# Optimization experiments

Hardware: AMD Instinct MI355X
Metric: run time of the kernel (lower is better)

## Reference

```python
"""Hybrid bidirectional encoder layer (DeepNorm post-LN, adaLN conditioning) applied to two request groups with shared weights.

Inputs:
  x_prompt (BATCH, SEQ, D_MODEL), x_sample (DEC_BATCH, DEC_SEQ, D_MODEL)
  c_prompt (BATCH, D_MODEL),      c_sample (DEC_BATCH, D_MODEL)
  per-layer weights stacked on a leading DEPTH axis.
Outputs: (y_prompt (BATCH, SEQ, D_MODEL), y_sample (DEC_BATCH, DEC_SEQ, D_MODEL)).

Per layer:
  mixer sub-layer: h = LN(x)*(1+scale)+shift; one combined input projection -> [q|k|v|lru_x|lru_y|gate_attn|gate_lru];
    branch A: differential attention (rotary on q1,q2,k1,k2), branch B: centred width-4 depthwise conv + forward and
    backward RG-LRU scans summed, times GeLU(lru_y); each branch projected to D_MODEL, merged by per-channel sigmoid gates,
    one output projection; x <- LN(alpha*x + gate*mix).
  ffn sub-layer: SwiGLU with adaLN modulation; x <- LN(alpha*x + gate*ffn).
"""
import math
import jax, jax.numpy as jnp
from jax import lax

D_MODEL = 1024
BATCH = 8
SEQ = 4096
DEPTH = 1
DEC_BATCH = 32
DEC_SEQ = 2048

N_HEADS = 8
HEAD_DIM = 64
V_DIM = 2 * HEAD_DIM
QK_WIDTH = 2 * N_HEADS * HEAD_DIM
ATTN_WIDTH = N_HEADS * V_DIM
ROPE_THETA = 10000.0
Q_BLOCK = 128
RMS_EPS = 1e-5
LRU_WIDTH = 1024
LRU_BLOCKS = 16
LRU_BLOCK = LRU_WIDTH // LRU_BLOCKS
LRU_C = 8.0
CONV_WIDTH = 4
CONV_LEFT = 2
GATE_WIDTH = D_MODEL
IN_WIDTH = 2 * QK_WIDTH + ATTN_WIDTH + 2 * LRU_WIDTH + 2 * GATE_WIDTH
IN_SPLITS = [QK_WIDTH, 2 * QK_WIDTH, 2 * QK_WIDTH + ATTN_WIDTH,
             2 * QK_WIDTH + ATTN_WIDTH + LRU_WIDTH,
             2 * QK_WIDTH + ATTN_WIDTH + 2 * LRU_WIDTH,
             2 * QK_WIDTH + ATTN_WIDTH + 2 * LRU_WIDTH + GATE_WIDTH]
D_FF = ((8 * D_MODEL + 3 * 256 - 1) // (3 * 256)) * 256
ALPHA = (2.0 * DEPTH) ** 0.25
BETA = (8.0 * DEPTH) ** -0.25
LN_EPS = 1e-5


def layer_norm(x, g=None, b=None):
    xf = x.astype(jnp.float32)
    mu = jnp.mean(xf, axis=-1, keepdims=True)
    var = jnp.mean(jnp.square(xf - mu), axis=-1, keepdims=True)
    y = (xf - mu) * lax.rsqrt(var + LN_EPS)
    if g is not None:
        y = y * g.astype(jnp.float32) + b.astype(jnp.float32)
    return y.astype(x.dtype)


def rope_tables(seq):
    inv = 1.0 / (ROPE_THETA ** (jnp.arange(0, HEAD_DIM, 2, dtype=jnp.float32) / HEAD_DIM))
    ang = jnp.arange(seq, dtype=jnp.float32)[:, None] * inv[None, :]
    return jnp.cos(ang), jnp.sin(ang)


def apply_rope(t, cos, sin):
    tf = t.astype(jnp.float32)
    t1, t2 = jnp.split(tf, 2, axis=-1)
    c = cos[:, None, :]
    s = sin[:, None, :]
    return jnp.concatenate([t1 * c - t2 * s, t2 * c + t1 * s], axis=-1).astype(t.dtype)


def diff_attention(q, k, v, lam, lambda_init, subln_g):
    B, S = q.shape[0], q.shape[1]
    q = q.reshape(B, S, N_HEADS, 2, HEAD_DIM) * (HEAD_DIM ** -0.5)
    k = k.reshape(B, S, N_HEADS, 2, HEAD_DIM)
    nblk = S // Q_BLOCK
    qb = q.reshape(B, nblk, Q_BLOCK, N_HEADS, 2, HEAD_DIM).transpose(1, 0, 2, 3, 4, 5)

    def block(qi):
        s = jnp.einsum('bqhcd,bkhcd->bhcqk', qi, k).astype(jnp.float32)
        p = jax.nn.softmax(s, axis=-1)
        w = p[:, :, 0] - lam * p[:, :, 1]
        return jnp.einsum('bhqk,bkhe->bqhe', w.astype(v.dtype), v)

    o = lax.map(block, qb)
    o = o.transpose(1, 0, 2, 3, 4).reshape(B, S, N_HEADS, V_DIM)
    of = o.astype(jnp.float32)
    of = of * lax.rsqrt(jnp.mean(jnp.square(of), axis=-1, keepdims=True) + RMS_EPS)
    of = of * subln_g.astype(jnp.float32) * (1.0 - lambda_init)
    return of.reshape(B, S, ATTN_WIDTH).astype(v.dtype)


def centred_dwconv(x, w, b):
    S = x.shape[1]
    xp = jnp.pad(x, ((0, 0), (CONV_LEFT, CONV_WIDTH - 1 - CONV_LEFT), (0, 0)))
    y = b
    for tap in range(CONV_WIDTH):
        y = y + w[tap] * xp[:, tap:tap + S]
    return y


def block_diag(x, w, b):
    B, S = x.shape[0], x.shape[1]
    xb = x.reshape(B, S, LRU_BLOCKS, LRU_BLOCK)
    return jnp.einsum('bsnd,nde->bsne', xb, w).reshape(B, S, LRU_WIDTH) + b


def rg_lru(x, w_gates, b_gates, lam, reverse):
    r = jax.nn.sigmoid(block_diag(x, w_gates[0], b_gates[0]).astype(jnp.float32))
    i = jax.nn.sigmoid(block_diag(x, w_gates[1], b_gates[1]).astype(jnp.float32))
    log_a = -LRU_C * r * jax.nn.softplus(-lam.astype(jnp.float32))
    a = jnp.exp(log_a)
    drive = jnp.sqrt(-jnp.expm1(2.0 * log_a)) * (i * x.astype(jnp.float32))

    def combine(left, right):
        a1, b1 = left
        a2, b2 = right
        return a1 * a2, a2 * b1 + b2

    _, h = lax.associative_scan(combine, (a, drive), axis=1, reverse=reverse)
    return h


def encoder_layer(x, c, cos, sin, lambda_init, w_ada, b_ada, w_in, lambda_q1, lambda_k1, lambda_q2,
                  lambda_k2, subln_g, conv_w, conv_b, w_lru_gates, b_lru_gates, lru_lambda,
                  w_attn_branch, w_lru_branch, w_out, ln1_g, ln1_b, w_ffn_in, w_ffn_out, ln2_g, ln2_b):
    B, S = x.shape[0], x.shape[1]
    mod = jax.nn.silu(c) @ w_ada + b_ada
    sh1, sc1, g1, sh2, sc2, g2 = [m[:, None, :] for m in jnp.split(mod, 6, axis=-1)]

    h = layer_norm(x) * (1.0 + sc1) + sh1
    proj = h @ w_in
    q, k, v, xr, yr, ga, gl = jnp.split(proj, IN_SPLITS, axis=-1)
    q = apply_rope(q.reshape(B, S, 2 * N_HEADS, HEAD_DIM), cos, sin)
    k = apply_rope(k.reshape(B, S, 2 * N_HEADS, HEAD_DIM), cos, sin)
    v = v.reshape(B, S, N_HEADS, V_DIM)
    lam = (jnp.exp(jnp.sum(lambda_q1.astype(jnp.float32) * lambda_k1.astype(jnp.float32)))
           - jnp.exp(jnp.sum(lambda_q2.astype(jnp.float32) * lambda_k2.astype(jnp.float32)))
           + lambda_init)
    attn = diff_attention(q, k, v, lam, lambda_init, subln_g)

    xc = centred_dwconv(xr, conv_w, conv_b)
    rec = (rg_lru(xc, w_lru_gates[0], b_lru_gates[0], lru_lambda[0], False)
           + rg_lru(xc, w_lru_gates[1], b_lru_gates[1], lru_lambda[1], True))
    rec = (rec.astype(x.dtype) * jax.nn.gelu(yr))

    merged = jax.nn.sigmoid(ga) * (attn @ w_attn_branch) + jax.nn.sigmoid(gl) * (rec @ w_lru_branch)
    x = layer_norm(ALPHA * x + g1 * (merged @ w_out), ln1_g, ln1_b)

    h = layer_norm(x) * (1.0 + sc2) + sh2
    gate, up = jnp.split(h @ w_ffn_in, 2, axis=-1)
    f = (jax.nn.silu(gate) * up) @ w_ffn_out
    x = layer_norm(ALPHA * x + g2 * f, ln2_g, ln2_b)
    return x


def run_trunk(x, c, w_ada, b_ada, w_in, lambda_q1, lambda_k1, lambda_q2, lambda_k2, subln_g,
              conv_w, conv_b, w_lru_gates, b_lru_gates, lru_lambda, w_attn_branch, w_lru_branch,
              w_out, ln1_g, ln1_b, w_ffn_in, w_ffn_out, ln2_g, ln2_b):
    cos, sin = rope_tables(x.shape[1])
    for l in range(DEPTH):
        lambda_init = 0.8 - 0.6 * math.exp(-0.3 * l)
        x = encoder_layer(x, c, cos, sin, lambda_init, w_ada[l], b_ada[l], w_in[l], lambda_q1[l],
                          lambda_k1[l], lambda_q2[l], lambda_k2[l], subln_g[l], conv_w[l], conv_b[l],
                          w_lru_gates[l], b_lru_gates[l], lru_lambda[l], w_attn_branch[l],
                          w_lru_branch[l], w_out[l], ln1_g[l], ln1_b[l], w_ffn_in[l], w_ffn_out[l],
                          ln2_g[l], ln2_b[l])
    return x


def setup_inputs(seed: int = 0) -> dict:
    key = jax.random.key(seed)
    ks = jax.random.split(key, 32)
    f32 = jnp.float32
    nrm = lambda k, shape, s: jax.random.normal(k, shape, f32) * s
    u = jax.random.uniform(ks[20], (DEPTH, 2, LRU_WIDTH), f32, minval=0.9, maxval=0.999)
    a = u ** (1.0 / LRU_C)
    lru_lambda = jnp.log(a) - jnp.log1p(-a)
    return {
        'x_prompt': nrm(ks[0], (BATCH, SEQ, D_MODEL), 1.0),
        'x_sample': nrm(ks[1], (DEC_BATCH, DEC_SEQ, D_MODEL), 1.0),
        'c_prompt': nrm(ks[2], (BATCH, D_MODEL), 1.0),
        'c_sample': nrm(ks[3], (DEC_BATCH, D_MODEL), 1.0),
        'w_ada': nrm(ks[4], (DEPTH, D_MODEL, 6 * D_MODEL), D_MODEL ** -0.5 * 0.5),
        'b_ada': nrm(ks[5], (DEPTH, 6 * D_MODEL), 0.02),
        'w_in': nrm(ks[6], (DEPTH, D_MODEL, IN_WIDTH), D_MODEL ** -0.5),
        'lambda_q1': nrm(ks[7], (DEPTH, HEAD_DIM), 0.1),
        'lambda_k1': nrm(ks[8], (DEPTH, HEAD_DIM), 0.1),
        'lambda_q2': nrm(ks[9], (DEPTH, HEAD_DIM), 0.1),
        'lambda_k2': nrm(ks[10], (DEPTH, HEAD_DIM), 0.1),
        'subln_g': 1.0 + nrm(ks[11], (DEPTH, V_DIM), 0.02),
        'conv_w': nrm(ks[12], (DEPTH, CONV_WIDTH, LRU_WIDTH), CONV_WIDTH ** -0.5),
        'conv_b': nrm(ks[13], (DEPTH, LRU_WIDTH), 0.02),
        'w_lru_gates': nrm(ks[14], (DEPTH, 2, 2, LRU_BLOCKS, LRU_BLOCK, LRU_BLOCK), LRU_BLOCK ** -0.5),
        'b_lru_gates': nrm(ks[15], (DEPTH, 2, 2, LRU_WIDTH), 0.02),
        'lru_lambda': lru_lambda,
        'w_attn_branch': nrm(ks[16], (DEPTH, ATTN_WIDTH, D_MODEL), ATTN_WIDTH ** -0.5),
        'w_lru_branch': nrm(ks[17], (DEPTH, LRU_WIDTH, D_MODEL), LRU_WIDTH ** -0.5),
        'w_out': nrm(ks[18], (DEPTH, D_MODEL, D_MODEL), D_MODEL ** -0.5 * BETA),
        'ln1_g': 1.0 + nrm(ks[19], (DEPTH, D_MODEL), 0.02),
        'ln1_b': nrm(ks[21], (DEPTH, D_MODEL), 0.02),
        'w_ffn_in': nrm(ks[22], (DEPTH, D_MODEL, 2 * D_FF), D_MODEL ** -0.5),
        'w_ffn_out': nrm(ks[23], (DEPTH, D_FF, D_MODEL), D_FF ** -0.5 * BETA),
        'ln2_g': 1.0 + nrm(ks[24], (DEPTH, D_MODEL), 0.02),
        'ln2_b': nrm(ks[25], (DEPTH, D_MODEL), 0.02),
    }


def reference(x_prompt, x_sample, c_prompt, c_sample, w_ada, b_ada, w_in, lambda_q1, lambda_k1,
              lambda_q2, lambda_k2, subln_g, conv_w, conv_b, w_lru_gates, b_lru_gates, lru_lambda,
              w_attn_branch, w_lru_branch, w_out, ln1_g, ln1_b, w_ffn_in, w_ffn_out, ln2_g, ln2_b):
    y_prompt = run_trunk(x_prompt, c_prompt, w_ada, b_ada, w_in, lambda_q1, lambda_k1, lambda_q2,
                         lambda_k2, subln_g, conv_w, conv_b, w_lru_gates, b_lru_gates, lru_lambda,
                         w_attn_branch, w_lru_branch, w_out, ln1_g, ln1_b, w_ffn_in, w_ffn_out,
                         ln2_g, ln2_b)
    y_sample = run_trunk(x_sample, c_sample, w_ada, b_ada, w_in, lambda_q1, lambda_k1, lambda_q2,
                         lambda_k2, subln_g, conv_w, conv_b, w_lru_gates, b_lru_gates, lru_lambda,
                         w_attn_branch, w_lru_branch, w_out, ln1_g, ln1_b, w_ffn_in, w_ffn_out,
                         ln2_g, ln2_b)
    return (y_prompt, y_sample)
```

## Files before the change

kernel.hip:

```cpp
#include <hip/hip_runtime.h>
#include <hip/hip_cooperative_groups.h>
#include <cstdio>
#include <cstdint>
namespace cg = cooperative_groups;

#ifndef PH_MASK
#define PH_MASK 0x1FFF
#endif
#define PHON(k) ((PH_MASK >> (k)) & 1)
#ifndef MK_MULTI
#define MK_MULTI 0
#endif

#define LAS __attribute__((address_space(3)))
typedef unsigned short bf16_t;
typedef short bf16x8 __attribute__((ext_vector_type(8)));
typedef short s16x4 __attribute__((ext_vector_type(4)));
typedef float f32x2 __attribute__((ext_vector_type(2)));
typedef float f32x4 __attribute__((ext_vector_type(4)));
typedef float f32x16 __attribute__((ext_vector_type(16)));
typedef unsigned u32x2 __attribute__((ext_vector_type(2)));
typedef unsigned u32x4 __attribute__((ext_vector_type(4)));

constexpr int DM = 1024, INW = 7168, DFF = 2816;
constexpr int M_P = 8 * 4096, M_S = 32 * 2048, M_ALL = M_P + M_S;
constexpr int CH = 32768, NCHUNK = 3;
constexpr int NMODROWS = 40;
constexpr float ALPHA = 1.189207115002721f;
constexpr float LN_EPS = 1e-5f;
constexpr float LOG2E = 1.4426950408889634f;

constexpr size_t MiB = 1u << 20;
constexpr size_t WS_WIN = 0, WS_WAB = 14 * MiB, WS_WLB = 16 * MiB, WS_WOUT = 18 * MiB, WS_WFI = 20 * MiB, WS_WFO = 31 * MiB, WS_WG = 37 * MiB;
constexpr size_t WS_MODP = 38 * MiB, WS_ROPE = 42 * MiB, WS_MISC = 43 * MiB, WS_AGG = 44 * MiB, WS_MOD = 52 * MiB;
constexpr size_t WS_H = 64 * MiB, WS_ATTN = 128 * MiB, WS_REC = 192 * MiB, WS_MRG = 256 * MiB, WS_X1 = 320 * MiB, WS_PROJ = 448 * MiB, WS_END = 896 * MiB;

constexpr int LDS_BYTES = 155648;

__device__ __forceinline__ unsigned cvt_pk_bf16(float lo, float hi) { unsigned r; asm volatile("v_cvt_pk_bf16_f32 %0, %1, %2" : "=v"(r) : "v"(lo), "v"(hi)); return r; }
__device__ __forceinline__ unsigned f2bf(float f) { unsigned u = __builtin_bit_cast(unsigned, f); return (u + 0x7fffu + ((u >> 16) & 1u)) >> 16; }
__device__ __forceinline__ float bf2f(unsigned short h) { return __uint_as_float((unsigned)h << 16); }
__device__ __forceinline__ float bflo(unsigned w) { return __uint_as_float(w << 16); }
__device__ __forceinline__ float bfhi(unsigned w) { return __uint_as_float(w & 0xffff0000u); }
__device__ __forceinline__ float fast_exp(float x) { return __builtin_amdgcn_exp2f(x * LOG2E); }
__device__ __forceinline__ float sigmoidf_(float x) { return __builtin_amdgcn_rcpf(1.0f + fast_exp(-x)); }
__device__ __forceinline__ float wave_sum(float v) {
#pragma unroll
    for (int o = 1; o < 64; o <<= 1) v += __shfl_xor(v, o);
    return v;
}
__device__ __forceinline__ int batch_of_row(int grow) { return grow < M_P ? (grow >> 12) : 8 + ((grow - M_P) >> 11); }

// ... 415 lines not shown
            for (int d0 = 0; d0 < 4; ++d0) Ow[(long)orow * DM + d0 * 32 + r32] = (bf16_t)f2bf(o[d0][r] * ss[r] * gsc[d0]); }
    }
    __syncthreads();
#undef SLOAD
#undef SWRITE
#undef SWAIT
#undef RESC
}
#undef SBAR
}

template <bool APPLY>
__device__ __forceinline__ void lru_phase(LAS unsigned char* lds, int vcu, int G, int wave, int lane,
                                          const bf16_t* __restrict__ PROJ, bf16_t* __restrict__ REC, const bf16_t* __restrict__ WG,
                                          const float* __restrict__ conv_w, const float* __restrict__ conv_b, const float* __restrict__ b_gates,
                                          const float* __restrict__ lru_lam, f32x2* __restrict__ AGG, int S) {
    const int r32 = lane & 31, hi = lane >> 5;
    LAS unsigned char* T = lds + wave * 19456; LAS unsigned char* Y = T + 9792;
    constexpr int ntc = CH / 64, ntask = ntc * 16;
    const int ncs = S / 64;
    for (int task = vcu * 8 + wave; task < ntask; task += G * 8) {
        const int n = task & 15, tc = task >> 4, t0 = tc * 64, cs = tc % ncs, s0 = cs * 64;
#pragma unroll
        for (int i = 0; i < 9; ++i) { const int rr = (lane >> 3) + 8 * i;
            if (rr < 68) { const int sp = s0 - 2 + rr; u32x4 v = (u32x4){0u, 0u, 0u, 0u};
                if (sp >= 0 && sp < S) v = *(const u32x4*)(PROJ + (size_t)(t0 - 2 + rr) * INW + 3072 + n * 64 + (lane & 7) * 8);
                *(LAS u32x4*)(T + rr * 144 + (lane & 7) * 16) = v; } }
        if (APPLY) {
#pragma unroll
            for (int i = 0; i < 8; ++i) { const int rr = (lane >> 3) + 8 * i;
                const u32x4 v = *(const u32x4*)(PROJ + (size_t)(t0 + rr) * INW + 4096 + n * 64 + (lane & 7) * 8);
// ... 40 lines not shown
                asm volatile("" ::: "memory");
#pragma unroll
                for (int ks = 0; ks < 4; ++ks) {
                    const bf16x8 br = *(const bf16x8*)(wrp + 16 * ks), bi = *(const bf16x8*)(wip + 16 * ks);
#pragma unroll
                    for (int ti = 0; ti < 2; ++ti) {
                        const bf16x8 af = *(const LAS bf16x8*)(T + (r32 + 32 * ti) * 144 + (16 * ks + 8 * hi) * 2);
                        pr[ti] = __builtin_amdgcn_mfma_f32_32x32x16_bf16(af, br, pr[ti], 0, 0, 0);
                        pi[ti] = __builtin_amdgcn_mfma_f32_32x32x16_bf16(af, bi, pi[ti], 0, 0, 0);
                    }
                }
                const float bias_r = b_gates[(dir * 2 + 0) * 1024 + ch], bias_i = b_gates[(dir * 2 + 1) * 1024 + ch];
                const float lamv = lru_lam[dir * 1024 + ch];
                const float z = fast_exp(-lamv);
                const float sp = (z < 0.05f) ? z * (1.0f + z * (-0.5f + z * (0.33333333f + z * (-0.25f + z * 0.2f)))) : __logf(1.0f + z);
                const float cdir = -8.0f * sp;
#pragma unroll
                for (int ti = 0; ti < 2; ++ti)
#pragma unroll
                    for (int r = 0; r < 16; ++r) {
                        const float rg = sigmoidf_(pr[ti][r] + bias_r), ig = sigmoidf_(pi[ti][r] + bias_i);
                        const float la = cdir * rg, a = fast_exp(la), y = 2.0f * la;
                        const float omp = -y * (1.0f + y * (0.5f + y * (0.16666667f + y * (0.041666668f + y * (0.0083333338f + y * 0.0013888889f)))));
                        const float om = (y > -0.3f) ? omp : (1.0f - a * a);
                        const float xv = bf2f(*(const LAS unsigned short*)(T + (32 * ti + (r & 3) + 8 * (r >> 2) + 4 * hi) * 144 + e * 2));
                        pr[ti][r] = a; pi[ti][r] = __builtin_amdgcn_sqrtf(om) * ig * xv;
                    }
#pragma unroll
                for (int ti = 0; ti < 2; ++ti)
#pragma unroll
                    for (int q = 0; q < 4; ++q) {
                        if (dir == 0) {
#pragma unroll
                            for (int k = 1; k < 4; ++k) { const int ix = 4 * q + k; pi[ti][ix] = fmaf(pr[ti][ix], pi[ti][ix - 1], pi[ti][ix]); pr[ti][ix] = pr[ti][ix] * pr[ti][ix - 1]; }
                        } else {
#pragma unroll
                            for (int k = 2; k >= 0; --k) { const int ix = 4 * q + k; pi[ti][ix] = fmaf(pr[ti][ix], pi[ti][ix + 1], pi[ti][ix]); pr[ti][ix] = pr[ti][ix] * pr[ti][ix + 1]; }
                        }
                    }
                float h = 0.f;
                if (APPLY) {
                    if (dir == 0) { const f32x2* ap = AGG + ((size_t)(0 * ntc + (tc - cs))) * 1024 + ch;
                        for (int c2 = 0; c2 < cs; ++c2) { const f32x2 ab = ap[(size_t)c2 * 1024]; h = fmaf(ab.x, h, ab.y); } }
                    else { const f32x2* ap = AGG + ((size_t)(1 * ntc + (tc - cs))) * 1024 + ch;
                        for (int c2 = ncs - 1; c2 > cs; --c2) { const f32x2 ab = ap[(size_t)c2 * 1024]; h = fmaf(ab.x, h, ab.y); } }
                }
                float hin[8]; float pa = 1.f;
#pragma unroll
                for (int gg = 0; gg < 16; ++gg) {
                    const int g = (dir == 0) ? gg : 15 - gg, j = g >> 1, ti = j >> 2, q = j & 3, cix = (dir == 0) ? 4 * q + 3 : 4 * q;
                    const bool own = ((g & 1) == hi);
                    const float Pc = pr[ti][cix], Lc = pi[ti][cix];
                    const float ho = fmaf(Pc, h, Lc);
                    const float ot = __shfl_xor(ho, 32);
                    if ((g & 1) == ((dir == 0) ? 0 : 1)) hin[j] = h;
                    hin[j] = own ? h : hin[j];
                    h = own ? ho : ot;
                    if ((g & 1) == 0) pa *= Pc;
                }
                if (APPLY) {
#pragma unroll
// ... 37 lines not shown
template <int MODE>
__device__ __forceinline__ void transpose_item(const float* __restrict__ W, int K, int N, bf16_t* __restrict__ WT, LAS float* scr, int item, int lane) {
    const int nblk = N / 32, kb = item / nblk, nb = item % nblk, k0 = 64 * kb, n0 = 32 * nb;
    const int scol = sigma_col<MODE>(n0 + (lane & 31));
#pragma unroll 8
    for (int i = 0; i < 32; ++i) { const int kk = 2 * i + (lane >> 5); scr[kk * 33 + (lane & 31)] = W[(size_t)(k0 + kk) * N + scol]; }
    asm volatile("s_waitcnt lgkmcnt(0)" ::: "memory");
    const int c = lane & 7;
#pragma unroll
    for (int j = 0; j < 4; ++j) { const int nn = (lane >> 3) + 8 * j; const LAS float* s = scr + (8 * c) * 33 + nn;
        u32x4 o; o.x = f2bf(s[0 * 33]) | (f2bf(s[1 * 33]) << 16); o.y = f2bf(s[2 * 33]) | (f2bf(s[3 * 33]) << 16); o.z = f2bf(s[4 * 33]) | (f2bf(s[5 * 33]) << 16); o.w = f2bf(s[6 * 33]) | (f2bf(s[7 * 33]) << 16);
        *(u32x4*)(WT + (size_t)(n0 + nn) * K + k0 + 8 * c) = o; }
    asm volatile("s_waitcnt lgkmcnt(0)" ::: "memory");
}

struct KArgs { const float* in[26]; float* out; unsigned char* ws; int ph_lo, ph_hi; };
constexpr int NPHASE = 2 + NCHUNK * 10;

__global__ void __launch_bounds__(512, 2) mk_fwd(KArgs a) {
    extern __shared__ __attribute__((aligned(16))) unsigned char lds[];
    cg::grid_group grid = cg::this_grid();
    const int G = gridDim.x, bx = blockIdx.x;
    const int vcu = (G % 8 == 0) ? (bx % 8) * (G / 8) + bx / 8 : bx;
    const int NGW = G * 8;
    LAS unsigned char* ldsl = (LAS unsigned char*)lds;

    for (int ph = a.ph_lo; ph < a.ph_hi; ++ph) {
        size_t zoff = 0; asm volatile("" : "+s"(zoff));
        unsigned char* ws = a.ws + zoff;
        int tid = threadIdx.x; asm volatile("" : "+v"(tid));
        const int lane = tid & 63, wave = __builtin_amdgcn_readfirstlane(tid >> 6), gw = vcu * 8 + wave;
        bf16_t* Win_t = (bf16_t*)(ws + WS_WIN); bf16_t* Wab_t = (bf16_t*)(ws + WS_WAB); bf16_t* Wlb_t = (bf16_t*)(ws + WS_WLB); bf16_t* Wout_t = (bf16_t*)(ws + WS_WOUT);
        bf16_t* Wfi_t = (bf16_t*)(ws + WS_WFI); bf16_t* Wfo_t = (bf16_t*)(ws + WS_WFO); bf16_t* WG = (bf16_t*)(ws + WS_WG);
        float* MODP = (float*)(ws + WS_MODP); float* MOD = (float*)(ws + WS_MOD); float* ROPE = (float*)(ws + WS_ROPE); float* MISC = (float*)(ws + WS_MISC);
        f32x2* AGG = (f32x2*)(ws + WS_AGG);
        bf16_t* Hb = (bf16_t*)(ws + WS_H); bf16_t* ATTN = (bf16_t*)(ws + WS_ATTN); bf16_t* REC = (bf16_t*)(ws + WS_REC); bf16_t* MRG = (bf16_t*)(ws + WS_MRG);
        float* X1 = (float*)(ws + WS_X1); bf16_t* PROJ = (bf16_t*)(ws + WS_PROJ); bf16_t* ACT = (bf16_t*)(ws + WS_PROJ);
        const int kk = (ph >= 2) ? (ph - 2) % 10 : -1, chunk = (ph >= 2) ? (ph - 2) / 10 : 0;
        if (ph > a.ph_lo && !(kk == 0 && chunk > 0)) grid.sync();
        const int row0 = chunk * CH, S = (chunk == 0) ? 4096 : 2048, b0 = batch_of_row(row0);
        const float* xin = (chunk == 0) ? a.in[0] : a.in[1] + (size_t)(row0 - M_P) * DM;
        float* outc = a.out + (size_t)row0 * DM;

        if (ph == 0 && PHON(10)) {
            LAS float* scr = (LAS float*)(ldsl + wave * 16384);
            constexpr int I_IN = (DM / 64) * (INW / 32), I_SQ = (DM / 64) * (DM / 32), I_FI = (DM / 64) * (2 * DFF / 32), I_FO = (DFF / 64) * (DM / 32), I_G = 64 * 2;
            constexpr int NITEMS = I_IN + 3 * I_SQ + I_FI + I_FO + I_G;
            for (int it = gw; it < NITEMS; it += NGW) {
                int r = it;
                if (r < I_IN) { transpose_item<1>(a.in[6], DM, INW, Win_t, scr, r, lane); continue; } r -= I_IN;
                if (r < I_SQ) { transpose_item<0>(a.in[17], DM, DM, Wab_t, scr, r, lane); continue; } r -= I_SQ;
                if (r < I_SQ) { transpose_item<0>(a.in[18], DM, DM, Wlb_t, scr, r, lane); continue; } r -= I_SQ;
                if (r < I_SQ) { transpose_item<0>(a.in[19], DM, DM, Wout_t, scr, r, lane); continue; } r -= I_SQ;
                if (r < I_FI) { transpose_item<2>(a.in[22], DM, 2 * DFF, Wfi_t, scr, r, lane); continue; } r -= I_FI;
                if (r < I_FO) { transpose_item<0>(a.in[23], DFF, DM, Wfo_t, scr, r, lane); continue; } r -= I_FO;
                { const int mat = r >> 1; transpose_item<0>(a.in[14] + (size_t)mat * 4096, 64, 64, WG + (size_t)mat * 4096, scr, r & 1, lane); }
            }
            for (int idx = gw * 64 + lane; idx < 4096 * 32; idx += NGW * 64) {
                const int pos = idx >> 5, i = idx & 31;
// ... 15 lines not shown
                for (int kb = 0; kb < 4; ++kb) {
                    const int kbase = kq * 256 + kb * 64;
                    float sil[8];
#pragma unroll
                    for (int r = 0; r < 8; ++r) { const int row = rg * 8 + r; const float cv = (row < 8) ? a.in[2][row * DM + kbase + lane] : a.in[3][(row - 8) * DM + kbase + lane]; sil[r] = cv * sigmoidf_(cv); }
#pragma unroll 8
                    for (int j = 0; j < 64; ++j) {
                        const float w = a.in[4][(size_t)(kbase + j) * 6144 + col];
#pragma unroll
                        for (int r = 0; r < 8; ++r) accm[r] = fmaf(__int_as_float(__builtin_amdgcn_readlane(__float_as_int(sil[r]), j)), w, accm[r]);
                    }
                }
#pragma unroll
                for (int r = 0; r < 8; ++r) MODP[((size_t)kq * NMODROWS + rg * 8 + r) * 6144 + col] = accm[r];
            }
        } else if (ph == 1 && PHON(11)) {
            for (int idx = gw * 64 + lane; idx < NMODROWS * 6144; idx += NGW * 64) {
                const int col = idx % 6144;
                MOD[idx] = a.in[5][col] + ((MODP[idx] + MODP[(size_t)NMODROWS * 6144 + idx]) + (MODP[(size_t)2 * NMODROWS * 6144 + idx] + MODP[(size_t)3 * NMODROWS * 6144 + idx]));
            }
        } else if (kk == 0 && PHON(0)) {
            for (int row = gw; row < CH; row += NGW) {
                const int b = batch_of_row(row0 + row);
                const f32x4* xr = (const f32x4*)(xin + (size_t)row * DM) + lane;
                f32x4 v[4]; float s = 0.f;
#pragma unroll
                for (int j = 0; j < 4; ++j) { v[j] = xr[64 * j]; s += (v[j].x + v[j].y) + (v[j].z + v[j].w); }
                const float mean = wave_sum(s) * (1.f / DM); float s2 = 0.f;
#pragma unroll
                for (int j = 0; j < 4; ++j) { v[j] = v[j] - mean; s2 += (v[j].x * v[j].x + v[j].y * v[j].y) + (v[j].z * v[j].z + v[j].w * v[j].w); }
                const float rstd = __builtin_amdgcn_rsqf(wave_sum(s2) * (1.f / DM) + LN_EPS);
                const f32x4* shp = (const f32x4*)(MOD + (size_t)b * 6144) + lane; const f32x4* scp = (const f32x4*)(MOD + (size_t)b * 6144 + 1024) + lane;
                u32x2* o8 = (u32x2*)(Hb + (size_t)row * DM) + lane;
#pragma unroll
                for (int j = 0; j < 4; ++j) { const f32x4 sc = scp[64 * j], sh = shp[64 * j]; const f32x4 y = v[j] * rstd * (sc + 1.0f) + sh;
                    u32x2 w; w.x = cvt_pk_bf16(y.x, y.y); w.y = cvt_pk_bf16(y.z, y.w); o8[64 * j] = w; }
            }
        } else if (kk == 1 && PHON(1)) {
            pg8::Gemm g{Hb, Win_t, nullptr, nullptr, CH, INW, DM}; pg8::StaticOrder so; so.init(CH, INW, G, bx);
            pg8::EpiProj E{PROJ, (const f32x4*)ROPE, S};
            pg8::gemm_phase<pg8::EpiProj, false>(ldsl, g, so, E);
        } else if (kk == 2 && PHON(2)) {
            const float lam = MISC[0];
            const int nqb = S / 128, nunits = (CH / S) * 8 * nqb;
            for (int i = 0;; ++i) {
                const int unit = i * G + vcu; if (unit >= nunits) break;
                const int bh = unit / nqb, qb = unit % nqb, b = bh >> 3, h = bh & 7;
                const size_t rowbase = (size_t)b * S;
                att::attn_unit(PROJ + (rowbase + (size_t)qb * 128) * INW + h * 128, PROJ + rowbase * INW + 1024 + h * 128, PROJ + rowbase * INW + 2048 + h * 128,
                               ATTN + (rowbase + (size_t)qb * 128) * DM + h * 128, S, (char*)lds, lam, a.in[11]);
            }
            __syncthreads();
            if (PHON(12)) lru_phase<false>(ldsl, vcu, G, wave, lane, PROJ, REC, WG, a.in[12], a.in[13], a.in[15], a.in[16], AGG, S);
        } else if (kk == 3 && PHON(3)) {
            lru_phase<true>(ldsl, vcu, G, wave, lane, PROJ, REC, WG, a.in[12], a.in[13], a.in[15], a.in[16], AGG, S);
        } else if (kk == 4 && PHON(4)) {
            pg8::Gemm g{ATTN, Wab_t, REC, Wlb_t, CH, DM, DM}; pg8::StaticOrder so; so.init(CH, DM, G, bx);
            pg8::EpiMerge E{MRG, PROJ};
            pg8::gemm_phase<pg8::EpiMerge, true>(ldsl, g, so, E);
        } else if (kk == 5 && PHON(5)) {
            pg8::Gemm g{MRG, Wout_t, nullptr, nullptr, CH, DM, DM}; pg8::StaticOrder so; so.init(CH, DM, G, bx);
            pg8::EpiRes E{xin, outc, MOD + 2048, S, b0};
            pg8::gemm_phase<pg8::EpiRes, false>(ldsl, g, so, E);
        } else if (kk == 6 && PHON(6)) {
            for (int row = gw; row < CH; row += NGW) {
                const int b = batch_of_row(row0 + row);
                const f32x4* yr = (const f32x4*)(outc + (size_t)row * DM) + lane;
                f32x4 v[4]; float s = 0.f;
#pragma unroll
                for (int j = 0; j < 4; ++j) { v[j] = yr[64 * j]; s += (v[j].x + v[j].y) + (v[j].z + v[j].w); }
                float mean = wave_sum(s) * (1.f / DM); float s2 = 0.f;
#pragma unroll
                for (int j = 0; j < 4; ++j) { v[j] = v[j] - mean; s2 += (v[j].x * v[j].x + v[j].y * v[j].y) + (v[j].z * v[j].z + v[j].w * v[j].w); }
                float rstd = __builtin_amdgcn_rsqf(wave_sum(s2) * (1.f / DM) + LN_EPS);
                f32x4* x1p = (f32x4*)(X1 + (size_t)row * DM) + lane;
                s = 0.f;
#pragma unroll
                for (int j = 0; j < 4; ++j) { const f32x4 gg = ((const f32x4*)a.in[20])[lane + 64 * j], bb = ((const f32x4*)a.in[21])[lane + 64 * j];
                    v[j] = v[j] * rstd * gg + bb; x1p[64 * j] = v[j]; s += (v[j].x + v[j].y) + (v[j].z + v[j].w); }
                mean = wave_sum(s) * (1.f / DM); s2 = 0.f;
#pragma unroll
                for (int j = 0; j < 4; ++j) { v[j] = v[j] - mean; s2 += (v[j].x * v[j].x + v[j].y * v[j].y) + (v[j].z * v[j].z + v[j].w * v[j].w); }
                rstd = __builtin_amdgcn_rsqf(wave_sum(s2) * (1.f / DM) + LN_EPS);
                const f32x4* shp = (const f32x4*)(MOD + (size_t)b * 6144 + 3072) + lane; const f32x4* scp = (const f32x4*)(MOD + (size_t)b * 6144 + 4096) + lane;
                u32x2* o8 = (u32x2*)(Hb + (size_t)row * DM) + lane;
#pragma unroll
                for (int j = 0; j < 4; ++j) { const f32x4 sc = scp[64 * j], sh = shp[64 * j]; const f32x4 y = v[j] * rstd * (sc + 1.0f) + sh;
                    u32x2 w; w.x = cvt_pk_bf16(y.x, y.y); w.y = cvt_pk_bf16(y.z, y.w); o8[64 * j] = w; }
            }
        } else if (kk == 7 && PHON(7)) {
            pg8::Gemm g{Hb, Wfi_t, nullptr, nullptr, CH, 2 * DFF, DM}; pg8::StaticOrder so; so.init(CH, 2 * DFF, G, bx);
            pg8::EpiSwiGLU E{ACT};
            pg8::gemm_phase<pg8::EpiSwiGLU, false>(ldsl, g, so, E);
        } else if (kk == 8 && PHON(8)) {
            pg8::Gemm g{ACT, Wfo_t, nullptr, nullptr, CH, DM, DFF}; pg8::StaticOrder so; so.init(CH, DM, G, bx);
            pg8::EpiRes E{X1, outc, MOD + 5120, S, b0};
            pg8::gemm_phase<pg8::EpiRes, false>(ldsl, g, so, E);
        } else if (kk == 9 && PHON(9)) {
            for (int row = gw; row < CH; row += NGW) {
                f32x4* yr = (f32x4*)(outc + (size_t)row * DM) + lane;
                f32x4 v[4]; float s = 0.f;
#pragma unroll
                for (int j = 0; j < 4; ++j) { v[j] = yr[64 * j]; s += (v[j].x + v[j].y) + (v[j].z + v[j].w); }
                const float mean = wave_sum(s) * (1.f / DM); float s2 = 0.f;
#pragma unroll
                for (int j = 0; j < 4; ++j) { v[j] = v[j] - mean; s2 += (v[j].x * v[j].x + v[j].y * v[j].y) + (v[j].z * v[j].z + v[j].w * v[j].w); }
                const float rstd = __builtin_amdgcn_rsqf(wave_sum(s2) * (1.f / DM) + LN_EPS);
#pragma unroll
                for (int j = 0; j < 4; ++j) { const f32x4 gg = ((const f32x4*)a.in[24])[lane + 64 * j], bb = ((const f32x4*)a.in[25])[lane + 64 * j];
                    yr[64 * j] = v[j] * rstd * gg + bb; }
            }
        }
    }
}

extern "C" void kernel_launch(void* const* d_in, const int* in_sizes, int n_in, void* d_out, int out_size, void* d_ws, size_t ws_size, hipStream_t stream) {
    static int grid = 0;
    if (grid == 0) {
        if (n_in != 26 || out_size != M_ALL * DM || ws_size < WS_END) { fprintf(stderr, "kernel_launch: unexpected shapes n_in %d out %d ws %zu (need %zu)\n", n_in, out_size, ws_size, (size_t)WS_END); grid = -1; return; }
        int dev = 0, cus = 0, per_cu = 0;
        hipGetDevice(&dev); hipDeviceGetAttribute(&cus, hipDeviceAttributeMultiprocessorCount, dev);
        if (hipFuncSetAttribute((const void*)mk_fwd, hipFuncAttributeMaxDynamicSharedMemorySize, LDS_BYTES) != hipSuccess) { fprintf(stderr, "kernel_launch: hipFuncSetAttribute failed\n"); grid = -1; return; }
        hipOccupancyMaxActiveBlocksPerMultiprocessor(&per_cu, (const void*)mk_fwd, 512, LDS_BYTES);
        (void)hipGetLastError();
        if (per_cu < 1) fprintf(stderr, "kernel_launch: occupancy query says %d blocks/CU\n", per_cu);
// ... 16 lines not shown
```

Baseline: 8.398 ms.

## Add hierarchical XCD barrier, precompute LRU carries, reorder phases, unroll LN rows

Replaces most grid.sync calls with a custom two-level barrier: blocks first synchronise within their XCD, then one block per XCD synchronises across XCDs, with a spin timeout. The LRU scan now splits into a chunk-summary pass, a separate carry-prefix pass fused into the attention phase, and an apply pass that reads one precomputed carry instead of walking all earlier chunk aggregates. The RG-LRU gate math drops the small-argument polynomial for 1-a^2 in favour of fmaf, and the LayerNorm phases process two rows per wave. The carry pass adds a phase and barrier, and the simpler 1-a^2 form may lose accuracy when a is near 1.

```diff
diff --git a/kernel.hip b/kernel.hip
--- a/kernel.hip
+++ b/kernel.hip
@@ -5,9 +5,12 @@
 namespace cg = cooperative_groups;
 
 #ifndef PH_MASK
-#define PH_MASK 0x1FFF
+#define PH_MASK 0xFFFF
 #endif
 #define PHON(k) ((PH_MASK >> (k)) & 1)
+#ifndef REP_MASK
+#define REP_MASK 0
+#endif
 #ifndef MK_MULTI
 #define MK_MULTI 0
 #endif
@@ -33,9 +36,10 @@
 constexpr size_t MiB = 1u << 20;
 constexpr size_t WS_WIN = 0, WS_WAB = 14 * MiB, WS_WLB = 16 * MiB, WS_WOUT = 18 * MiB, WS_WFI = 20 * MiB, WS_WFO = 31 * MiB, WS_WG = 37 * MiB;
 constexpr size_t WS_MODP = 38 * MiB, WS_ROPE = 42 * MiB, WS_MISC = 43 * MiB, WS_AGG = 44 * MiB, WS_MOD = 52 * MiB;
+constexpr size_t WS_CARRY = 56 * MiB, WS_BAR = 60 * MiB;
 constexpr size_t WS_H = 64 * MiB, WS_ATTN = 128 * MiB, WS_REC = 192 * MiB, WS_MRG = 256 * MiB, WS_X1 = 320 * MiB, WS_PROJ = 448 * MiB, WS_END = 896 * MiB;
 
-constexpr int LDS_BYTES = 155648;
+constexpr int LDS_BYTES = 155648 + 64, LDS_ST_OFF = 155648;
 
 __device__ __forceinline__ unsigned cvt_pk_bf16(float lo, float hi) { unsigned r; asm volatile("v_cvt_pk_bf16_f32 %0, %1, %2" : "=v"(r) : "v"(lo), "v"(hi)); return r; }
 __device__ __forceinline__ unsigned f2bf(float f) { unsigned u = __builtin_bit_cast(unsigned, f); return (u + 0x7fffu + ((u >> 16) & 1u)) >> 16; }
@@ -481,7 +485,7 @@
 __device__ __forceinline__ void lru_phase(LAS unsigned char* lds, int vcu, int G, int wave, int lane,
                                           const bf16_t* __restrict__ PROJ, bf16_t* __restrict__ REC, const bf16_t* __restrict__ WG,
                                           const float* __restrict__ conv_w, const float* __restrict__ conv_b, const float* __restrict__ b_gates,
-                                          const float* __restrict__ lru_lam, f32x2* __restrict__ AGG, int S) {
+                                          const float* __restrict__ lru_lam, f32x2* __restrict__ AGG, const float* __restrict__ CARRY, int S) {
     const int r32 = lane & 31, hi = lane >> 5;
     LAS unsigned char* T = lds + wave * 19456; LAS unsigned char* Y = T + 9792;
     constexpr int ntc = CH / 64, ntask = ntc * 16;
@@ -552,15 +556,14 @@
                 const float lamv = lru_lam[dir * 1024 + ch];
                 const float z = fast_exp(-lamv);
                 const float sp = (z < 0.05f) ? z * (1.0f + z * (-0.5f + z * (0.33333333f + z * (-0.25f + z * 0.2f)))) : __logf(1.0f + z);
-                const float cdir = -8.0f * sp;
+                const float cdl2 = -8.0f * sp * LOG2E;
 #pragma unroll
                 for (int ti = 0; ti < 2; ++ti)
 #pragma unroll
                     for (int r = 0; r < 16; ++r) {
                         const float rg = sigmoidf_(pr[ti][r] + bias_r), ig = sigmoidf_(pi[ti][r] + bias_i);
-                        const float la = cdir * rg, a = fast_exp(la), y = 2.0f * la;
-                        const float omp = -y * (1.0f + y * (0.5f + y * (0.16666667f + y * (0.041666668f + y * (0.0083333338f + y * 0.0013888889f)))));
-                        const float om = (y > -0.3f) ? omp : (1.0f - a * a);
+                        const float a = __builtin_amdgcn_exp2f(cdl2 * rg);
+                        const float om = fmaf(-a, a, 1.0f);
                         const float xv = bf2f(*(const LAS unsigned short*)(T + (32 * ti + (r & 3) + 8 * (r >> 2) + 4 * hi) * 144 + e * 2));
                         pr[ti][r] = a; pi[ti][r] = __builtin_amdgcn_sqrtf(om) * ig * xv;
                     }
@@ -577,12 +580,7 @@
                         }
                     }
                 float h = 0.f;
-                if (APPLY) {
-                    if (dir == 0) { const f32x2* ap = AGG + ((size_t)(0 * ntc + (tc - cs))) * 1024 + ch;
-                        for (int c2 = 0; c2 < cs; ++c2) { const f32x2 ab = ap[(size_t)c2 * 1024]; h = fmaf(ab.x, h, ab.y); } }
-                    else { const f32x2* ap = AGG + ((size_t)(1 * ntc + (tc - cs))) * 1024 + ch;
-                        for (int c2 = ncs - 1; c2 > cs; --c2) { const f32x2 ab = ap[(size_t)c2 * 1024]; h = fmaf(ab.x, h, ab.y); } }
-                }
+                if (APPLY) h = CARRY[((size_t)(dir * ntc + tc)) * 1024 + ch];
                 float hin[8]; float pa = 1.f;
 #pragma unroll
                 for (int gg = 0; gg < 16; ++gg) {
@@ -650,8 +648,77 @@
     asm volatile("s_waitcnt lgkmcnt(0)" ::: "memory");
 }
 
+#define XB_TMO      128
+#define XB_XCNT(j)  (256  + 64 * (j))
+#define XB_XSUB(j)  (1280 + 64 * (j))
+#define XB_XGEN(j)  (2304 + 64 * (j))
+#define XB_TOP      3328
+#define XB_TOPGEN   3392
+#define XCD_BAR_WORDS 3456
+#define XB_SPIN_CAP (1u << 18)
+
+__device__ __forceinline__ unsigned xb_ld(unsigned* p)              { return __hip_atomic_load(p, __ATOMIC_RELAXED, __HIP_MEMORY_SCOPE_AGENT); }
+__device__ __forceinline__ unsigned xb_add(unsigned* p, unsigned v) { return __hip_atomic_fetch_add(p, v, __ATOMIC_RELAXED, __HIP_MEMORY_SCOPE_AGENT); }
+__device__ __forceinline__ unsigned xb_xcc_id() { return (unsigned)__builtin_amdgcn_s_getreg((3 << 11) | 20) & 0xFu; }
+#define XB_SPIN(cond, bar) do { unsigned _sp = 0; while (cond) { __builtin_amdgcn_s_sleep(1); \
+    if ((++_sp & 255u) == 0u) { if (xb_ld(&(bar)[XB_TMO])) break; if (_sp > XB_SPIN_CAP) { atomicAdd(&(bar)[XB_TMO], 1u); break; } } } } while (0)
+
+struct XcdBarrier {
+    unsigned* bar; unsigned x;
+    volatile LAS unsigned* st;
+};
+
+__device__ __forceinline__ XcdBarrier xcd_barrier_post(unsigned* bar, volatile LAS unsigned* st) {
+    XcdBarrier b; b.bar = bar; b.x = xb_xcc_id(); b.st = st;
+    if (threadIdx.x == 0) (void)xb_add(&bar[XB_XCNT(b.x)], 1u);
+    return b;
+}
+__device__ __forceinline__ void xcd_barrier_complete(unsigned* bar, unsigned x, unsigned& nloc, unsigned& nx) {
+    const unsigned G = gridDim.x * gridDim.y * gridDim.z;
+    unsigned sum, cnt, mine, sp = 0u;
+    for (;;) {
+        sum = 0u; cnt = 0u; mine = 0u;
+#pragma unroll
+        for (unsigned j = 0; j < 16; ++j) { const unsigned c = xb_ld(&bar[XB_XCNT(j)]); sum += c; cnt += (c > 0u) ? 1u : 0u; mine = (j == x) ? c : mine; }
+        if (sum == G) break;
+        __builtin_amdgcn_s_sleep(1);
+        if ((++sp & 255u) == 0u) { if (xb_ld(&bar[XB_TMO])) break; if (sp > XB_SPIN_CAP) { atomicAdd(&bar[XB_TMO], 1u); break; } }
+    }
+    nloc = mine > 0u ? mine : 1u; nx = cnt > 0u ? cnt : 1u;
+}
+
+__device__ __forceinline__ void xcd_barrier(const XcdBarrier& b) {
+    asm volatile("s_waitcnt vmcnt(0)" ::: "memory");
+    __syncthreads();
+    if (threadIdx.x == 0) {
+        unsigned* bar = b.bar;
+        __builtin_amdgcn_s_waitcnt(0);
+        unsigned nloc = b.st[0], nx = b.st[1];
+        if (nloc == 0u) { xcd_barrier_complete(bar, b.x, nloc, nx); b.st[0] = nloc; b.st[1] = nx; }
+        const unsigned old = xb_add(&bar[XB_XSUB(b.x)], 1u);
+        const unsigned gen = old / nloc;
+        if (old + 1u == (gen + 1u) * nloc) {
+            __builtin_amdgcn_fence(__ATOMIC_RELEASE, "agent");
+            asm volatile("s_waitcnt vmcnt(0)" ::: "memory");
+            const unsigned og = xb_add(&bar[XB_TOP], 1u);
+            const unsigned tg = og / nx;
+            if (og + 1u == (tg + 1u) * nx) xb_add(&bar[XB_TOPGEN], 1u);
+            else XB_SPIN(xb_ld(&bar[XB_TOPGEN]) == tg, bar);
+            __builtin_amdgcn_fence(__ATOMIC_ACQUIRE, "agent");
+            xb_add(&bar[XB_XGEN(b.x)], 1u);
+            asm volatile("s_waitcnt vmcnt(0)" ::: "memory");
+        } else {
+            XB_SPIN(xb_ld(&bar[XB_XGEN(b.x)]) == gen, bar);
+            __builtin_amdgcn_fence(__ATOMIC_ACQUIRE, "agent");
+            asm volatile("s_waitcnt vmcnt(0)" ::: "memory");
+        }
+    }
+    __syncthreads();
+}
+
 struct KArgs { const float* in[26]; float* out; unsigned char* ws; int ph_lo, ph_hi; };
-constexpr int NPHASE = 2 + NCHUNK * 10;
+constexpr int NPP = 11;
+constexpr int NPHASE = 2 + NCHUNK * NPP;
 
 __global__ void __launch_bounds__(512, 2) mk_fwd(KArgs a) {
     extern __shared__ __attribute__((aligned(16))) unsigned char lds[];
@@ -660,8 +727,17 @@
     const int vcu = (G % 8 == 0) ? (bx % 8) * (G / 8) + bx / 8 : bx;
     const int NGW = G * 8;
     LAS unsigned char* ldsl = (LAS unsigned char*)lds;
-
-    for (int ph = a.ph_lo; ph < a.ph_hi; ++ph) {
+    volatile LAS unsigned* xst = (volatile LAS unsigned*)(ldsl + LDS_ST_OFF);
+    unsigned* barw = (unsigned*)(a.ws + WS_BAR);
+    if (threadIdx.x < 16) xst[threadIdx.x] = 0u;
+    if (!MK_MULTI && a.ph_lo == 0 && blockIdx.x == 0) for (int u = threadIdx.x; u < XCD_BAR_WORDS; u += 512) __hip_atomic_store(barw + u, 0u, __ATOMIC_RELAXED, __HIP_MEMORY_SCOPE_AGENT);
+    __syncthreads();
+    XcdBarrier xbar; xbar.bar = barw; xbar.x = 0; xbar.st = xst;
+    bool xposted = false;
+
+    for (int it = 2 * a.ph_lo; it < 2 * a.ph_hi; ++it) {
+        const int ph = it >> 1, rep = it & 1;
+        if (rep && !(ph >= 2 && ((REP_MASK >> ((ph - 2) % NPP)) & 1))) continue;
         size_t zoff = 0; asm volatile("" : "+s"(zoff));
         unsigned char* ws = a.ws + zoff;
         int tid = threadIdx.x; asm volatile("" : "+v"(tid));
@@ -669,16 +745,19 @@
         bf16_t* Win_t = (bf16_t*)(ws + WS_WIN); bf16_t* Wab_t = (bf16_t*)(ws + WS_WAB); bf16_t* Wlb_t = (bf16_t*)(ws + WS_WLB); bf16_t* Wout_t = (bf16_t*)(ws + WS_WOUT);
         bf16_t* Wfi_t = (bf16_t*)(ws + WS_WFI); bf16_t* Wfo_t = (bf16_t*)(ws + WS_WFO); bf16_t* WG = (bf16_t*)(ws + WS_WG);
         float* MODP = (float*)(ws + WS_MODP); float* MOD = (float*)(ws + WS_MOD); float* ROPE = (float*)(ws + WS_ROPE); float* MISC = (float*)(ws + WS_MISC);
-        f32x2* AGG = (f32x2*)(ws + WS_AGG);
+        f32x2* AGG = (f32x2*)(ws + WS_AGG); float* CARRY = (float*)(ws + WS_CARRY);
         bf16_t* Hb = (bf16_t*)(ws + WS_H); bf16_t* ATTN = (bf16_t*)(ws + WS_ATTN); bf16_t* REC = (bf16_t*)(ws + WS_REC); bf16_t* MRG = (bf16_t*)(ws + WS_MRG);
         float* X1 = (float*)(ws + WS_X1); bf16_t* PROJ = (bf16_t*)(ws + WS_PROJ); bf16_t* ACT = (bf16_t*)(ws + WS_PROJ);
-        const int kk = (ph >= 2) ? (ph - 2) % 10 : -1, chunk = (ph >= 2) ? (ph - 2) / 10 : 0;
-        if (ph > a.ph_lo && !(kk == 0 && chunk > 0)) grid.sync();
+        const int kk = (ph >= 2) ? (ph - 2) % NPP : -1, chunk = (ph >= 2) ? (ph - 2) / NPP : 0;
+        if (it > 2 * a.ph_lo && !(kk == 0 && chunk > 0 && rep == 0)) {
+            if (!xposted) { grid.sync(); xbar = xcd_barrier_post(barw, xst); xposted = true; }
+            else xcd_barrier(xbar);
+        }
         const int row0 = chunk * CH, S = (chunk == 0) ? 4096 : 2048, b0 = batch_of_row(row0);
         const float* xin = (chunk == 0) ? a.in[0] : a.in[1] + (size_t)(row0 - M_P) * DM;
         float* outc = a.out + (size_t)row0 * DM;
 
-        if (ph == 0 && PHON(10)) {
+        if (ph == 0 && PHON(13)) {
             LAS float* scr = (LAS float*)(ldsl + wave * 16384);
             constexpr int I_IN = (DM / 64) * (INW / 32), I_SQ = (DM / 64) * (DM / 32), I_FI = (DM / 64) * (2 * DFF / 32), I_FO = (DFF / 64) * (DM / 32), I_G = 64 * 2;
             constexpr int NITEMS = I_IN + 3 * I_SQ + I_FI + I_FO + I_G;
@@ -724,33 +803,57 @@
 #pragma unroll
                 for (int r = 0; r < 8; ++r) MODP[((size_t)kq * NMODROWS + rg * 8 + r) * 6144 + col] = accm[r];
             }
-        } else if (ph == 1 && PHON(11)) {
+        } else if (ph == 1 && PHON(14)) {
             for (int idx = gw * 64 + lane; idx < NMODROWS * 6144; idx += NGW * 64) {
                 const int col = idx % 6144;
                 MOD[idx] = a.in[5][col] + ((MODP[idx] + MODP[(size_t)NMODROWS * 6144 + idx]) + (MODP[(size_t)2 * NMODROWS * 6144 + idx] + MODP[(size_t)3 * NMODROWS * 6144 + idx]));
             }
         } else if (kk == 0 && PHON(0)) {
-            for (int row = gw; row < CH; row += NGW) {
+            for (int row = 2 * gw; row < CH; row += 2 * NGW) {
                 const int b = batch_of_row(row0 + row);
-                const f32x4* xr = (const f32x4*)(xin + (size_t)row * DM) + lane;
-                f32x4 v[4]; float s = 0.f;
-#pragma unroll
-                for (int j = 0; j < 4; ++j) { v[j] = xr[64 * j]; s += (v[j].x + v[j].y) + (v[j].z + v[j].w); }
-                const float mean = wave_sum(s) * (1.f / DM); float s2 = 0.f;
-#pragma unroll
-                for (int j = 0; j < 4; ++j) { v[j] = v[j] - mean; s2 += (v[j].x * v[j].x + v[j].y * v[j].y) + (v[j].z * v[j].z + v[j].w * v[j].w); }
-                const float rstd = __builtin_amdgcn_rsqf(wave_sum(s2) * (1.f / DM) + LN_EPS);
+                f32x4 v[2][4]; float s[2], s2[2], mean[2], rstd[2];
+#pragma unroll
+                for (int u = 0; u < 2; ++u) { const f32x4* xr = (const f32x4*)(xin + (size_t)(row + u) * DM) + lane; s[u] = 0.f;
+#pragma unroll
+                    for (int j = 0; j < 4; ++j) { v[u][j] = xr[64 * j]; s[u] += (v[u][j].x + v[u][j].y) + (v[u][j].z + v[u][j].w); } }
+#pragma unroll
+                for (int u = 0; u < 2; ++u) mean[u] = wave_sum(s[u]) * (1.f / DM);
+#pragma unroll
+                for (int u = 0; u < 2; ++u) { s2[u] = 0.f;
+#pragma unroll
+                    for (int j = 0; j < 4; ++j) { v[u][j] = v[u][j] - mean[u]; s2[u] += (v[u][j].x * v[u][j].x + v[u][j].y * v[u][j].y) + (v[u][j].z * v[u][j].z + v[u][j].w * v[u][j].w); } }
+#pragma unroll
+                for (int u = 0; u < 2; ++u) rstd[u] = __builtin_amdgcn_rsqf(wave_sum(s2[u]) * (1.f / DM) + LN_EPS);
                 const f32x4* shp = (const f32x4*)(MOD + (size_t)b * 6144) + lane; const f32x4* scp = (const f32x4*)(MOD + (size_t)b * 6144 + 1024) + lane;
-                u32x2* o8 = (u32x2*)(Hb + (size_t)row * DM) + lane;
-#pragma unroll
-                for (int j = 0; j < 4; ++j) { const f32x4 sc = scp[64 * j], sh = shp[64 * j]; const f32x4 y = v[j] * rstd * (sc + 1.0f) + sh;
-                    u32x2 w; w.x = cvt_pk_bf16(y.x, y.y); w.y = cvt_pk_bf16(y.z, y.w); o8[64 * j] = w; }
+#pragma unroll
+                for (int j = 0; j < 4; ++j) { const f32x4 sc = scp[64 * j] + 1.0f, sh = shp[64 * j];
+#pragma unroll
+                    for (int u = 0; u < 2; ++u) { const f32x4 y = v[u][j] * rstd[u] * sc + sh;
+                        u32x2 w; w.x = cvt_pk_bf16(y.x, y.y); w.y = cvt_pk_bf16(y.z, y.w); ((u32x2*)(Hb + (size_t)(row + u) * DM) + lane)[64 * j] = w; } }
             }
         } else if (kk == 1 && PHON(1)) {
             pg8::Gemm g{Hb, Win_t, nullptr, nullptr, CH, INW, DM}; pg8::StaticOrder so; so.init(CH, INW, G, bx);
             pg8::EpiProj E{PROJ, (const f32x4*)ROPE, S};
             pg8::gemm_phase<pg8::EpiProj, false>(ldsl, g, so, E);
         } else if (kk == 2 && PHON(2)) {
+            lru_phase<false>(ldsl, vcu, G, wave, lane, PROJ, REC, WG, a.in[12], a.in[13], a.in[15], a.in[16], AGG, CARRY, S);
+        } else if (kk == 3 && PHON(3)) {
+            {
+                const int ncs = S / 64, nseq = CH / S, nwt = 2 * nseq * 16;
+                for (int t = gw; t < nwt; t += NGW) {
+                    const int dir = t / (nseq * 16), sq = (t / 16) % nseq, ch = (t & 15) * 64 + lane;
+                    const f32x2* ap = AGG + ((size_t)(dir * (CH / 64) + sq * ncs)) * 1024 + ch;
+                    float* cp = CARRY + ((size_t)(dir * (CH / 64) + sq * ncs)) * 1024 + ch;
+                    float h = 0.f;
+                    for (int c0 = 0; c0 < ncs; c0 += 8) {
+                        f32x2 ab[8];
+#pragma unroll
+                        for (int i = 0; i < 8; ++i) { const int c = (dir == 0) ? c0 + i : ncs - 1 - c0 - i; ab[i] = ap[(size_t)c * 1024]; }
+#pragma unroll
+                        for (int i = 0; i < 8; ++i) { const int c = (dir == 0) ? c0 + i : ncs - 1 - c0 - i; cp[(size_t)c * 1024] = h; h = fmaf(ab[i].x, h, ab[i].y); }
+                    }
+                }
+            }
             const float lam = MISC[0];
             const int nqb = S / 128, nunits = (CH / S) * 8 * nqb;
             for (int i = 0;; ++i) {
@@ -760,65 +863,78 @@
                 att::attn_unit(PROJ + (rowbase + (size_t)qb * 128) * INW + h * 128, PROJ + rowbase * INW + 1024 + h * 128, PROJ + rowbase * INW + 2048 + h * 128,
                                ATTN + (rowbase + (size_t)qb * 128) * DM + h * 128, S, (char*)lds, lam, a.in[11]);
             }
-            __syncthreads();
-            if (PHON(12)) lru_phase<false>(ldsl, vcu, G, wave, lane, PROJ, REC, WG, a.in[12], a.in[13], a.in[15], a.in[16], AGG, S);
-        } else if (kk == 3 && PHON(3)) {
-            lru_phase<true>(ldsl, vcu, G, wave, lane, PROJ, REC, WG, a.in[12], a.in[13], a.in[15], a.in[16], AGG, S);
         } else if (kk == 4 && PHON(4)) {
+            lru_phase<true>(ldsl, vcu, G, wave, lane, PROJ, REC, WG, a.in[12], a.in[13], a.in[15], a.in[16], AGG, CARRY, S);
+        } else if (kk == 5 && PHON(5)) {
             pg8::Gemm g{ATTN, Wab_t, REC, Wlb_t, CH, DM, DM}; pg8::StaticOrder so; so.init(CH, DM, G, bx);
             pg8::EpiMerge E{MRG, PROJ};
             pg8::gemm_phase<pg8::EpiMerge, true>(ldsl, g, so, E);
-        } else if (kk == 5 && PHON(5)) {
+        } else if (kk == 6 && PHON(6)) {
             pg8::Gemm g{MRG, Wout_t, nullptr, nullptr, CH, DM, DM}; pg8::StaticOrder so; so.init(CH, DM, G, bx);
             pg8::EpiRes E{xin, outc, MOD + 2048, S, b0};
             pg8::gemm_phase<pg8::EpiRes, false>(ldsl, g, so, E);
-        } else if (kk == 6 && PHON(6)) {
-            for (int row = gw; row < CH; row += NGW) {
+        } else if (kk == 7 && PHON(7)) {
+            for (int row = 2 * gw; row < CH; row += 2 * NGW) {
                 const int b = batch_of_row(row0 + row);
-                const f32x4* yr = (const f32x4*)(outc + (size_t)row * DM) + lane;
-                f32x4 v[4]; float s = 0.f;
-#pragma unroll
-                for (int j = 0; j < 4; ++j) { v[j] = yr[64 * j]; s += (v[j].x + v[j].y) + (v[j].z + v[j].w); }
-                float mean = wave_sum(s) * (1.f / DM); float s2 = 0.f;
-#pragma unroll
-                for (int j = 0; j < 4; ++j) { v[j] = v[j] - mean; s2 += (v[j].x * v[j].x + v[j].y * v[j].y) + (v[j].z * v[j].z + v[j].w * v[j].w); }
-                float rstd = __builtin_amdgcn_rsqf(wave_sum(s2) * (1.f / DM) + LN_EPS);
-                f32x4* x1p = (f32x4*)(X1 + (size_t)row * DM) + lane;
-                s = 0.f;
+                f32x4 v[2][4]; float s[2], s2[2], mean[2], rstd[2];
+#pragma unroll
+                for (int u = 0; u < 2; ++u) { const f32x4* yr = (const f32x4*)(outc + (size_t)(row + u) * DM) + lane; s[u] = 0.f;
+#pragma unroll
+                    for (int j = 0; j < 4; ++j) { v[u][j] = yr[64 * j]; s[u] += (v[u][j].x + v[u][j].y) + (v[u][j].z + v[u][j].w); } }
+#pragma unroll
+                for (int u = 0; u < 2; ++u) mean[u] = wave_sum(s[u]) * (1.f / DM);
+#pragma unroll
+                for (int u = 0; u < 2; ++u) { s2[u] = 0.f;
+#pragma unroll
+                    for (int j = 0; j < 4; ++j) { v[u][j] = v[u][j] - mean[u]; s2[u] += (v[u][j].x * v[u][j].x + v[u][j].y * v[u][j].y) + (v[u][j].z * v[u][j].z + v[u][j].w * v[u][j].w); } }
+#pragma unroll
+                for (int u = 0; u < 2; ++u) { rstd[u] = __builtin_amdgcn_rsqf(wave_sum(s2[u]) * (1.f / DM) + LN_EPS); s[u] = 0.f; }
 #pragma unroll
                 for (int j = 0; j < 4; ++j) { const f32x4 gg = ((const f32x4*)a.in[20])[lane + 64 * j], bb = ((const f32x4*)a.in[21])[lane + 64 * j];
-                    v[j] = v[j] * rstd * gg + bb; x1p[64 * j] = v[j]; s += (v[j].x + v[j].y) + (v[j].z + v[j].w); }
-                mean = wave_sum(s) * (1.f / DM); s2 = 0.f;
-#pragma unroll
-                for (int j = 0; j < 4; ++j) { v[j] = v[j] - mean; s2 += (v[j].x * v[j].x + v[j].y * v[j].y) + (v[j].z * v[j].z + v[j].w * v[j].w); }
-                rstd = __builtin_amdgcn_rsqf(wave_sum(s2) * (1.f / DM) + LN_EPS);
+#pragma unroll
+                    for (int u = 0; u < 2; ++u) { v[u][j] = v[u][j] * rstd[u] * gg + bb; ((f32x4*)(X1 + (size_t)(row + u) * DM) + lane)[64 * j] = v[u][j]; s[u] += (v[u][j].x + v[u][j].y) + (v[u][j].z + v[u][j].w); } }
+#pragma unroll
+                for (int u = 0; u < 2; ++u) mean[u] = wave_sum(s[u]) * (1.f / DM);
+#pragma unroll
+                for (int u = 0; u < 2; ++u) { s2[u] = 0.f;
+#pragma unroll
+                    for (int j = 0; j < 4; ++j) { v[u][j] = v[u][j] - mean[u]; s2[u] += (v[u][j].x * v[u][j].x + v[u][j].y * v[u][j].y) + (v[u][j].z * v[u][j].z + v[u][j].w * v[u][j].w); } }
+#pragma unroll
+                for (int u = 0; u < 2; ++u) rstd[u] = __builtin_amdgcn_rsqf(wave_sum(s2[u]) * (1.f / DM) + LN_EPS);
                 const f32x4* shp = (const f32x4*)(MOD + (size_t)b * 6144 + 3072) + lane; const f32x4* scp = (const f32x4*)(MOD + (size_t)b * 6144 + 4096) + lane;
-                u32x2* o8 = (u32x2*)(Hb + (size_t)row * DM) + lane;
-#pragma unroll
-                for (int j = 0; j < 4; ++j) { const f32x4 sc = scp[64 * j], sh = shp[64 * j]; const f32x4 y = v[j] * rstd * (sc + 1.0f) + sh;
-                    u32x2 w; w.x = cvt_pk_bf16(y.x, y.y); w.y = cvt_pk_bf16(y.z, y.w); o8[64 * j] = w; }
-            }
-        } else if (kk == 7 && PHON(7)) {
+#pragma unroll
+                for (int j = 0; j < 4; ++j) { const f32x4 sc = scp[64 * j] + 1.0f, sh = shp[64 * j];
+#pragma unroll
+                    for (int u = 0; u < 2; ++u) { const f32x4 y = v[u][j] * rstd[u] * sc + sh;
+                        u32x2 w; w.x = cvt_pk_bf16(y.x, y.y); w.y = cvt_pk_bf16(y.z, y.w); ((u32x2*)(Hb + (size_t)(row + u) * DM) + lane)[64 * j] = w; } }
+            }
+        } else if (kk == 8 && PHON(8)) {
             pg8::Gemm g{Hb, Wfi_t, nullptr, nullptr, CH, 2 * DFF, DM}; pg8::StaticOrder so; so.init(CH, 2 * DFF, G, bx);
             pg8::EpiSwiGLU E{ACT};
             pg8::gemm_phase<pg8::EpiSwiGLU, false>(ldsl, g, so, E);
-        } else if (kk == 8 && PHON(8)) {
+        } else if (kk == 9 && PHON(9)) {
             pg8::Gemm g{ACT, Wfo_t, nullptr, nullptr, CH, DM, DFF}; pg8::StaticOrder so; so.init(CH, DM, G, bx);
             pg8::EpiRes E{X1, outc, MOD + 5120, S, b0};
             pg8::gemm_phase<pg8::EpiRes, false>(ldsl, g, so, E);
-        } else if (kk == 9 && PHON(9)) {
-            for (int row = gw; row < CH; row += NGW) {
-                f32x4* yr = (f32x4*)(outc + (size_t)row * DM) + lane;
-                f32x4 v[4]; float s = 0.f;
-#pragma unroll
-                for (int j = 0; j < 4; ++j) { v[j] = yr[64 * j]; s += (v[j].x + v[j].y) + (v[j].z + v[j].w); }
-                const float mean = wave_sum(s) * (1.f / DM); float s2 = 0.f;
-#pragma unroll
-                for (int j = 0; j < 4; ++j) { v[j] = v[j] - mean; s2 += (v[j].x * v[j].x + v[j].y * v[j].y) + (v[j].z * v[j].z + v[j].w * v[j].w); }
-                const float rstd = __builtin_amdgcn_rsqf(wave_sum(s2) * (1.f / DM) + LN_EPS);
+        } else if (kk == 10 && PHON(10)) {
+            for (int row = 2 * gw; row < CH; row += 2 * NGW) {
+                f32x4 v[2][4]; float s[2], s2[2], mean[2], rstd[2];
+#pragma unroll
+                for (int u = 0; u < 2; ++u) { const f32x4* yr = (const f32x4*)(outc + (size_t)(row + u) * DM) + lane; s[u] = 0.f;
+#pragma unroll
+                    for (int j = 0; j < 4; ++j) { v[u][j] = yr[64 * j]; s[u] += (v[u][j].x + v[u][j].y) + (v[u][j].z + v[u][j].w); } }
+#pragma unroll
+                for (int u = 0; u < 2; ++u) mean[u] = wave_sum(s[u]) * (1.f / DM);
+#pragma unroll
+                for (int u = 0; u < 2; ++u) { s2[u] = 0.f;
+#pragma unroll
+                    for (int j = 0; j < 4; ++j) { v[u][j] = v[u][j] - mean[u]; s2[u] += (v[u][j].x * v[u][j].x + v[u][j].y * v[u][j].y) + (v[u][j].z * v[u][j].z + v[u][j].w * v[u][j].w); } }
+#pragma unroll
+                for (int u = 0; u < 2; ++u) rstd[u] = __builtin_amdgcn_rsqf(wave_sum(s2[u]) * (1.f / DM) + LN_EPS);
 #pragma unroll
                 for (int j = 0; j < 4; ++j) { const f32x4 gg = ((const f32x4*)a.in[24])[lane + 64 * j], bb = ((const f32x4*)a.in[25])[lane + 64 * j];
-                    yr[64 * j] = v[j] * rstd * gg + bb; }
+#pragma unroll
+                    for (int u = 0; u < 2; ++u) ((f32x4*)(outc + (size_t)(row + u) * DM) + lane)[64 * j] = v[u][j] * rstd[u] * gg + bb; }
             }
         }
     }
```

After: 7.644 ms. 1.1x faster.
